# Kernel tuning notes

Hardware: AMD Instinct MI355X
Metric: run time of the kernel (lower is better)

## Reference

```python
import math
import jax, jax.numpy as jnp
from jax import lax

D_MODEL = 1024
BATCH = 8
SEQ = 2048
DEPTH = 2
DEC_BATCH = 128
DEC_SEQ = 1
PAST_LEN = 16384

N_EVEN = (DEPTH + 1) // 2
N_ODD = DEPTH // 2
RMS_EPS = 1e-6
NORM_EPS = 1e-5

RET_HEADS = 4
RET_DK = D_MODEL // RET_HEADS // 2
RET_DV = D_MODEL // RET_HEADS
RET_QK_WIDTH = RET_HEADS * RET_DK
RET_V_WIDTH = RET_HEADS * RET_DV
RET_CHUNK = 128
ROPE_BASE = 10000.0

S5_GROUP = 16
S5_WIDTH = D_MODEL
S5_GROUPS = S5_WIDTH // S5_GROUP
S5_STATE = 64
S5_DT_MIN = 1e-3
S5_DT_MAX = 1e-1

HG_HEAD_DIM = 128
HG_WIDTH = D_MODEL
HG_HEADS = HG_WIDTH // HG_HEAD_DIM
HG_CHUNK = 64

MIX0_WIDTH = RET_V_WIDTH + S5_WIDTH
IN0_WIDTH = 2 * RET_QK_WIDTH + 2 * RET_V_WIDTH + 2 * S5_WIDTH
SPLIT0 = (RET_QK_WIDTH, 2 * RET_QK_WIDTH, 2 * RET_QK_WIDTH + RET_V_WIDTH,
          2 * RET_QK_WIDTH + 2 * RET_V_WIDTH, 2 * RET_QK_WIDTH + 2 * RET_V_WIDTH + S5_WIDTH)
IN1_WIDTH = 4 * HG_WIDTH


def rms_norm(x, w):
    x32 = x.astype(jnp.float32)
    y = x32 * lax.rsqrt(jnp.mean(x32 * x32, axis=-1, keepdims=True) + RMS_EPS)
    return y.astype(x.dtype) * w


def head_group_norm(o, w):
    mu = jnp.mean(o, axis=-1, keepdims=True)
    c = o - mu
    y = c * lax.rsqrt(jnp.mean(c * c, axis=-1, keepdims=True) + NORM_EPS)
    return y.reshape(o.shape[0], o.shape[1], -1) * w.astype(jnp.float32)


def head_rms_norm(o, w):
    y = o * lax.rsqrt(jnp.mean(o * o, axis=-1, keepdims=True) + RMS_EPS)
    return y.reshape(o.shape[0], o.shape[1], -1) * w.astype(jnp.float32)


def rotary(x, pos):
    half = x.shape[-1] // 2
    inv = ROPE_BASE ** (-jnp.arange(half, dtype=jnp.float32) / half)
    ang = pos.astype(jnp.float32)[:, None] * inv[None, :]
    cos = jnp.cos(ang)[None, :, None, :]
    sin = jnp.sin(ang)[None, :, None, :]
    x1, x2 = x[..., :half], x[..., half:]
    return jnp.concatenate([x1 * cos - x2 * sin, x1 * sin + x2 * cos], axis=-1)


def retention(q, k, v, s0):
    bsz, t, nh, _ = q.shape
    dv = v.shape[-1]
    blk = math.gcd(t, RET_CHUNK)
    nblk = t // blk
    log_gamma = jnp.log1p(-jnp.exp2(-5.0 - jnp.arange(nh, dtype=jnp.float32)))
    idx = jnp.arange(blk, dtype=jnp.float32)
    diff = idx[:, None] - idx[None, :]
    decay_mask = jnp.where(diff >= 0, jnp.exp(log_gamma[:, None, None] * jnp.maximum(diff, 0.0)), 0.0)
    q_decay = jnp.exp(log_gamma[:, None] * (idx + 1.0))[:, :, None]
    k_decay = jnp.exp(log_gamma[:, None] * (blk - 1.0 - idx))[:, :, None]
    blk_decay = jnp.exp(log_gamma * blk)[:, None, None]

    def to_blocks(a):
        return a.reshape(bsz, nblk, blk, nh, a.shape[-1]).transpose(1, 0, 3, 2, 4)

    def step(s, inp):
        qb, kb, vb = inp
        scores = jnp.einsum('bhld,bhmd->bhlm', qb, kb) * decay_mask
        o = (jnp.einsum('bhlm,bhme->bhle', scores, vb)
             + jnp.einsum('bhld,bhde->bhle', qb * q_decay, s))
        s = blk_decay * s + jnp.einsum('bhld,bhle->bhde', kb * k_decay, vb)
        return s, o

    s, o = lax.scan(step, s0, (to_blocks(q), to_blocks(k), to_blocks(v)))
    o = o.transpose(1, 0, 3, 2, 4).reshape(bsz, t, nh, dv)
    return o, s


def s5_scan(u, lam_re, lam_im, log_dt, b_re, b_im, c_re, c_im, d_skip, s0_re, s0_im):
    bsz, t, w = u.shape
    f32 = jnp.float32
    lam_re = lam_re.astype(f32); lam_im = lam_im.astype(f32)
    b_re = b_re.astype(f32); b_im = b_im.astype(f32)
    c_re = c_re.astype(f32); c_im = c_im.astype(f32)
    ug = u.reshape(bsz, t, S5_GROUPS, S5_GROUP).transpose(1, 0, 2, 3)
    dt = jnp.exp(log_dt.astype(f32))[:, None]
    mag = jnp.exp(lam_re * dt)
    ang = lam_im * dt
    lb_re = mag * jnp.cos(ang)
    lb_im = mag * jnp.sin(ang)
    nr = lb_re - 1.0
    den = lam_re * lam_re + lam_im * lam_im
    fac_re = (nr * lam_re + lb_im * lam_im) / den
    fac_im = (lb_im * lam_re - nr * lam_im) / den
    bb_re = fac_re[..., None] * b_re - fac_im[..., None] * b_im
    bb_im = fac_re[..., None] * b_im + fac_im[..., None] * b_re
    x_re = jnp.einsum('tbgc,gpc->tbgp', ug, bb_re)
    x_im = jnp.einsum('tbgc,gpc->tbgp', ug, bb_im)
    s0_re = s0_re.astype(f32); s0_im = s0_im.astype(f32)
    x_re = x_re.at[0].add(lb_re * s0_re - lb_im * s0_im)
    x_im = x_im.at[0].add(lb_re * s0_im + lb_im * s0_re)
    a_re = jnp.broadcast_to(lb_re, (t, 1, S5_GROUPS, S5_STATE))
    a_im = jnp.broadcast_to(lb_im, (t, 1, S5_GROUPS, S5_STATE))

    def combine(e1, e2):
        a1r, a1i, b1r, b1i = e1
        a2r, a2i, b2r, b2i = e2
        return (a2r * a1r - a2i * a1i, a2r * a1i + a2i * a1r,
                a2r * b1r - a2i * b1i + b2r, a2r * b1i + a2i * b1r + b2i)

    _, _, h_re, h_im = lax.associative_scan(combine, (a_re, a_im, x_re, x_im), axis=0)
    y = jnp.einsum('tbgp,gcp->tbgc', h_re, c_re) - jnp.einsum('tbgp,gcp->tbgc', h_im, c_im)
    y = y.transpose(1, 0, 2, 3).reshape(bsz, t, w) + d_skip.astype(f32) * u
    return y, h_re[-1], h_im[-1]


def hgrn2_chunkwise(q, log_f, k, i, s0):
    bsz, t, nh, dk = q.shape
    blk = math.gcd(t, HG_CHUNK)
    nblk = t // blk
    causal = jnp.tril(jnp.ones((blk, blk), dtype=bool))[:, :, None]

    def to_blocks(a):
        return a.reshape(bsz, nblk, blk, nh, a.shape[-1]).transpose(1, 0, 3, 2, 4)

    def step(s, inp):
        qb, fb, kb, ib = inp
        cum = jnp.cumsum(fb, axis=2)
        rel = cum[:, :, :, None, :] - cum[:, :, None, :, :]
        wdec = jnp.exp(jnp.where(causal, rel, -jnp.inf))
        att = jnp.einsum('bhld,bhlmd,bhmd->bhlm', qb, wdec, kb)
        o = (jnp.einsum('bhlm,bhme->bhle', att, ib)
             + jnp.einsum('bhld,bhde->bhle', qb * jnp.exp(cum), s))
        last = cum[:, :, -1:, :]
        s = (jnp.exp(last[:, :, 0, :])[..., None] * s
             + jnp.einsum('bhld,bhle->bhde', kb * jnp.exp(last - cum), ib))
        return s, o

    s, o = lax.scan(step, s0, (to_blocks(q), to_blocks(log_f), to_blocks(k), to_blocks(i)))
    o = o.transpose(1, 0, 3, 2, 4).reshape(bsz, t, nh, dk)
    return o, s


def hgrn_lower_bound(p, layer):
    sm = jax.nn.softmax(p.astype(jnp.float32), axis=0)
    return (jnp.cumsum(sm, axis=0) - sm[0])[layer]


def even_mixer(h, pos, s_ret, s5_re0, s5_im0, w_in, gn_w, lam_re, lam_im, log_dt,
               b_re, b_im, c_re, c_im, d_skip, glu_w, glu_b, w_out):
    bsz, t, _ = h.shape
    f32 = jnp.float32
    z = h @ w_in
    q, k, v, g_a, u, g_b = jnp.split(z, SPLIT0, axis=-1)
    q = rotary(q.astype(f32).reshape(bsz, t, RET_HEADS, RET_DK), pos)
    k = rotary(k.astype(f32).reshape(bsz, t, RET_HEADS, RET_DK), pos) * (RET_DK ** -0.5)
    v = v.astype(f32).reshape(bsz, t, RET_HEADS, RET_DV)
    o_ret, s_ret_new = retention(q, k, v, s_ret.astype(f32))
    a_out = head_group_norm(o_ret, gn_w).astype(h.dtype) * jax.nn.silu(g_a)
    y5, s5_re_new, s5_im_new = s5_scan(u.astype(f32), lam_re, lam_im, log_dt, b_re, b_im,
                                       c_re, c_im, d_skip, s5_re0, s5_im0)
    y5 = jax.nn.gelu(y5).astype(h.dtype)
    y5 = y5 * jax.nn.sigmoid(y5 @ glu_w + glu_b)
    b_out = y5 * jax.nn.silu(g_b)
    out = jnp.concatenate([a_out, b_out], axis=-1) @ w_out
    return out, s_ret_new, s5_re_new, s5_im_new


def odd_mixer(h, s_hg, lower_bound, w_in, norm_w, w_out):
    bsz, t, _ = h.shape
    f32 = jnp.float32
    z = h @ w_in
    q, f_raw, i, g = jnp.split(z, 4, axis=-1)
    q = jax.nn.silu(q.astype(f32))
    f_gate = lower_bound + (1.0 - lower_bound) * jax.nn.sigmoid(f_raw.astype(f32))
    log_f = jnp.log(f_gate)
    k = 1.0 - f_gate
    shp = (bsz, t, HG_HEADS, HG_HEAD_DIM)
    o, s_new = hgrn2_chunkwise(q.reshape(shp), log_f.reshape(shp), k.reshape(shp),
                               i.astype(f32).reshape(shp), s_hg.astype(f32))
    o = head_rms_norm(o, norm_w).astype(h.dtype) * jax.nn.silu(g)
    return o @ w_out, s_new


def trunk(x, pos, ret_s, s5r_s, s5i_s, hg_s, weights):
    (norm_w, final_norm_w, w_in0, ret_gn_w, s5_lam_re, s5_lam_im, s5_log_dt, s5_b_re, s5_b_im,
     s5_c_re, s5_c_im, s5_d, s5_glu_w, s5_glu_b, w_out0, w_in1, hg_lower_bounds, hg_norm_w, w_out1) = weights
    new_ret, new_s5r, new_s5i, new_hg = [], [], [], []
    for layer in range(DEPTH):
        h = rms_norm(x, norm_w[layer])
        if layer % 2 == 0:
            e = layer // 2
            mix, sr, s5r, s5i = even_mixer(h, pos, ret_s[e], s5r_s[e], s5i_s[e], w_in0[e], ret_gn_w[e],
                                           s5_lam_re[e], s5_lam_im[e], s5_log_dt[e], s5_b_re[e], s5_b_im[e],
                                           s5_c_re[e], s5_c_im[e], s5_d[e], s5_glu_w[e], s5_glu_b[e], w_out0[e])
            new_ret.append(sr.astype(x.dtype))
            new_s5r.append(s5r.astype(x.dtype))
            new_s5i.append(s5i.astype(x.dtype))
        else:
            o_idx = layer // 2
            lb = hgrn_lower_bound(hg_lower_bounds, layer)
            mix, sh = odd_mixer(h, hg_s[o_idx], lb, w_in1[o_idx], hg_norm_w[o_idx], w_out1[o_idx])
            new_hg.append(sh.astype(x.dtype))
        x = x + mix
    y = rms_norm(x, final_norm_w)
    return y, jnp.stack(new_ret), jnp.stack(new_s5r), jnp.stack(new_s5i), jnp.stack(new_hg)


def setup_inputs(seed: int = 0) -> dict:
    key = jax.random.key(seed)
    ks = jax.random.split(key, 32)
    f32 = jnp.float32

    def nrm(k, shape, scale):
        return jax.random.normal(k, shape, f32) * scale

    n_idx = jnp.arange(S5_STATE, dtype=f32)
    return {
# ... rest of the reference not shown
```

## Files before the change

kernel.hip:

```cpp
#include <hip/hip_runtime.h>
#include <hip/hip_cooperative_groups.h>
#include <cstdio>
namespace cg = cooperative_groups;

#ifndef PH_MAX
#define PH_MAX 13
#endif
#ifndef COOP
#define COOP 1
#endif

typedef unsigned short bf16_t;
typedef short bf16x8 __attribute__((ext_vector_type(8)));
typedef float f32x4 __attribute__((ext_vector_type(4)));
typedef unsigned u32x4 __attribute__((ext_vector_type(4)));
typedef unsigned u32x2 __attribute__((ext_vector_type(2)));
#define LAS __attribute__((address_space(3)))
#define DEVI __device__ __forceinline__

constexpr int TT = 2048, NBP = 8, MP = 16384, MS = 128, DM = 1024;
constexpr size_t MiB = (size_t)1 << 20;
constexpr size_t O_YP = 0, O_YS = 16777216, O_RETP = 16908288, O_RETS = 17956864, O_S5RP = 34734080, O_S5IP = 34766848,
                 O_S5RS = 34799616, O_S5IS = 35323904, O_HGP = 35848192, O_HGS = 36896768;
constexpr size_t WS_WIN0T = 0, WS_BT1 = 10 * MiB, WS_KT = 18 * MiB, WS_WGLUT = 34 * MiB, WS_WOUT0T = 36 * MiB, WS_WIN1T = 40 * MiB,
                 WS_BT2 = 48 * MiB, WS_Q = 60 * MiB, WS_KN = 76 * MiB, WS_VT = 92 * MiB, WS_SGA = 124 * MiB, WS_SGB = 156 * MiB,
                 WS_A2 = 188 * MiB, WS_Y5 = 0, WS_X1B = 60 * MiB, WS_SG1 = 0, WS_Q1 = 96 * MiB, WS_CUM = 128 * MiB, WS_IT = 192 * MiB,
                 WS_HKV = 32 * MiB;
constexpr size_t WS_MISC = 240 * MiB;
constexpr size_t WS_WOUT1T = WS_MISC;
constexpr size_t WS_ROPE = WS_MISC + 2 * MiB;
constexpr size_t WS_SSQ1 = WS_ROPE + 1280 * 1024;
constexpr size_t WS_SSQ2 = WS_SSQ1 + MiB;
constexpr size_t WS_H0S = WS_SSQ2 + MiB;
constexpr size_t WS_ZS = WS_H0S + 512 * 1024;
constexpr size_t WS_Y5S = WS_ZS + 2560 * 1024;
constexpr size_t WS_MIX0S = WS_Y5S + 512 * 1024;
constexpr size_t WS_X1S = WS_MIX0S + MiB;
constexpr size_t WS_X1SB = WS_X1S + 512 * 1024;
constexpr size_t WS_Z1S = WS_X1SB + 512 * 1024;
constexpr size_t WS_O1S = WS_Z1S + 2 * MiB;
constexpr size_t WS_BBG = WS_O1S + 512 * 1024;
constexpr size_t WS_LAM1 = WS_BBG + 512 * 1024;
constexpr size_t WS_LAM16 = WS_LAM1 + 32 * 1024;
constexpr size_t WS_LB = WS_LAM16 + 32 * 1024;
constexpr size_t WS_SSQ1S = WS_LB + 4096;
constexpr size_t WS_SSQ2S = WS_SSQ1S + MiB;
constexpr size_t WS_END = WS_SSQ2S + MiB;
constexpr size_t WS_XCNT = WS_END;
static_assert(WS_XCNT + 1024 <= 256 * MiB, "workspace overflow");

struct Params {
    const float *xp, *xs, *sret, *s5r, *s5i, *shg, *normw, *fnormw, *win0, *gnw, *lamre, *lamim, *logdt, *bre, *bim, *cre, *cim, *s5d,
        *gluw, *glub, *wout0, *win1, *hglb, *hgnw, *wout1;
    float* out;
    char* ws;
    int ph_lo, ph_hi;
};

DEVI bf16_t f2bf(float f) { unsigned u = __float_as_uint(f); u += 0x7FFFu + ((u >> 16) & 1u); return (bf16_t)(u >> 16); }
DEVI float bf2f(bf16_t b) { return __uint_as_float(((unsigned)b) << 16); }
DEVI unsigned pack2(float lo, float hi) { return (unsigned)f2bf(lo) | ((unsigned)f2bf(hi) << 16); }
DEVI float bflo(unsigned w) { return __uint_as_float(w << 16); }
DEVI float bfhi(unsigned w) { return __uint_as_float(w & 0xffff0000u); }
DEVI float sigm(float x) { return 1.f / (1.f + __expf(-x)); }
DEVI float silu_(float x) { return x * sigm(x); }
DEVI float gelu_(float x) { float u = 1.5957691216f * (x + 0.044715f * x * x * x); return x / (1.f + __expf(-u)); }
DEVI u32x2 pack4(f32x4 v) { u32x2 r; r.x = pack2(v[0], v[1]); r.y = pack2(v[2], v[3]); return r; }
DEVI float wave_sum(float v) {
#pragma unroll
    for (int o = 32; o > 0; o >>= 1) v += __shfl_xor(v, o);
    return v;
}
DEVI float grp16_sum(float v) { v += __shfl_xor(v, 1); v += __shfl_xor(v, 2); v += __shfl_xor(v, 4); v += __shfl_xor(v, 8); return v; }
DEVI f32x4 mfma16(bf16x8 a, bf16x8 b, f32x4 c) { return __builtin_amdgcn_mfma_f32_16x16x32_bf16(a, b, c, 0, 0, 0); }
DEVI float row_rstd16(const float* ssq, size_t row) {
    const f32x4 a = *(const f32x4*)(ssq + row * 4), b = *(const f32x4*)(ssq + (MP + row) * 4), c = *(const f32x4*)(ssq + (2 * (size_t)MP + row) * 4), d = *(const f32x4*)(ssq + (3 * (size_t)MP + row) * 4);
    float s = (a[0] + a[1] + a[2] + a[3]) + (b[0] + b[1] + b[2] + b[3]) + (c[0] + c[1] + c[2] + c[3]) + (d[0] + d[1] + d[2] + d[3]);
    return rsqrtf(s * (1.0f / 1024.0f) + 1e-6f);
}

constexpr int BM = 256, BK = 64, HALF = 128, HTB = HALF * BK * 2, NXCD = 8, WGM = 8;
DEVI int lds_byte(int r, int c) { const int st = (r >> 4) * 2 + (c >> 5), rr = r & 15, cc = c & 31, ob = rr * 64 + cc * 2; return st * 1024 + (ob ^ (((ob >> 9) & 1) << 5)); }
DEVI void stage_rc(int b, int& R, int& C) { const int st = b / 1024, sb = b % 1024, swz = sb ^ (((sb >> 9) & 1) << 5); R = (st >> 1) * 16 + swz / 64; C = (st & 1) * 32 + (swz % 64) / 2; }

enum { K_Q = 0, K_K, K_VT, K_GA, K_U, K_GB, K_SIN0, K_E5, K_Y5, K_GLU, K_SGLU, K_OUT0, K_SOUT0, K_Q1, K_F, K_IT, K_G1, K_SIN1, K_OUT1, K_SOUT1 };
enum { L_IN0 = 0, L_IN0S, L_GA, L_GB, L_GLU, L_GLUS, L_OUT0, L_OUT0S, L_IN1, L_IN1S, L_OUT1, L_OUT1S };

struct Unit { const char* a; const char* b; int kind, pm, pn; };

DEVI void static_order(int L, int nM, int nN, int& pm, int& pn) {
    const int nwg = nM * nN; int wgid = L;
    { const int q = nwg / NXCD, r = nwg % NXCD, xcd = wgid % NXCD, off = wgid / NXCD; wgid = (xcd < r ? xcd * (q + 1) : r * (q + 1) + (xcd - r) * q) + off; }
    const int nig = WGM * nN, gid = wgid / nig, fm = gid * WGM, gsz = (nM - fm) < WGM ? (nM - fm) : WGM;
    pm = fm + ((wgid % nig) % gsz); pn = (wgid % nig) / gsz;
}

struct Sched {
    int list, G, c; char* wsp; float* outp;
    DEVI bool next(int i, Unit& u) const {
        const int L = i * G + c; const char* ws = wsp;
        switch (list) {
        case L_IN0: {
            if (L >= 1280) return false; int pm, pn; static_order(L, 64, 20, pm, pn); u.pm = pm; u.pn = pn;
            const char* h0 = (const char*)(outp + O_RETS);
            if (pn >= 4 && pn < 8) { u.kind = K_VT; u.a = ws + WS_WIN0T + (size_t)(1024 + 256 * (pn - 4)) * 2048; u.b = h0 + (size_t)pm * 256 * 2048; }
            else { u.kind = pn < 2 ? K_Q : pn < 4 ? K_K : pn < 12 ? K_GA : pn < 16 ? K_U : K_GB; u.a = h0 + (size_t)pm * 256 * 2048; u.b = ws + WS_WIN0T + (size_t)pn * 256 * 2048; }
            return true; }
        case L_IN0S: if (L >= 20) return false; u.pm = 0; u.pn = L; u.kind = K_SIN0; u.a = ws + WS_H0S; u.b = ws + WS_WIN0T + (size_t)L * 256 * 2048; return true;
        case L_GA: if (L >= 256) return false; u.pm = L & 3; u.pn = L >> 2; u.kind = K_E5; u.a = ws + WS_A2 + ((size_t)(L >> 2) * 1024 + (L & 3) * 256) * 768; u.b = ws + WS_BT1 + (size_t)(L >> 2) * 256 * 512; return true;
        case L_GB: if (L >= 256) return false; u.pm = L & 3; u.pn = L >> 2; u.kind = K_Y5; u.a = ws + WS_A2 + ((size_t)(L >> 2) * 1024 + (L & 3) * 256) * 768; u.b = ws + WS_BT2 + (size_t)(L >> 2) * 256 * 768; return true;
        case L_GLU: { if (L >= 256) return false; int pm, pn; static_order(L, 64, 4, pm, pn); u.pm = pm; u.pn = pn; u.kind = K_GLU; u.a = ws + WS_Y5 + (size_t)pm * 256 * 32; u.b = ws + WS_WGLUT + (size_t)pn * 256 * 2048; return true; }
        case L_GLUS: if (L >= 4) return false; u.pm = 0; u.pn = L; u.kind = K_SGLU; u.a = ws + WS_Y5S; u.b = ws + WS_WGLUT + (size_t)L * 256 * 2048; return true;
        case L_OUT0: { if (L >= 256) return false; int pm, pn; static_order(L, 64, 4, pm, pn); u.pm = pm; u.pn = pn; u.kind = K_OUT0; u.a = (const char*)(outp + O_HGS) + (size_t)pm * 256 * 4096; u.b = ws + WS_WOUT0T + (size_t)pn * 256 * 4096; return true; }
        case L_OUT0S: if (L >= 4) return false; u.pm = 0; u.pn = L; u.kind = K_SOUT0; u.a = ws + WS_MIX0S; u.b = ws + WS_WOUT0T + (size_t)L * 256 * 4096; return true;
        case L_IN1: {
            if (L >= 1024) return false; int pm, pn; static_order(L, 64, 16, pm, pn); u.pm = pm; u.pn = pn;
            if (pn >= 8 && pn < 12) { u.kind = K_IT; u.a = ws + WS_WIN1T + (size_t)(256 * pn) * 2048; u.b = ws + WS_X1B + (size_t)pm * 256 * 2048; }
            else { u.kind = pn < 4 ? K_Q1 : pn < 8 ? K_F : K_G1; u.a = ws + WS_X1B + (size_t)pm * 256 * 2048; u.b = ws + WS_WIN1T + (size_t)pn * 256 * 2048; }
            return true; }
        case L_IN1S: if (L >= 16) return false; u.pm = 0; u.pn = L; u.kind = K_SIN1; u.a = ws + WS_X1SB; u.b = ws + WS_WIN1T + (size_t)L * 256 * 2048; return true;
        case L_OUT1: { if (L >= 256) return false; int pm, pn; static_order(L, 64, 4, pm, pn); u.pm = pm; u.pn = pn; u.kind = K_OUT1; u.a = ws + WS_Q1 + (size_t)pm * 256 * 2048; u.b = ws + WS_WOUT1T + (size_t)pn * 256 * 2048; return true; }
        case L_OUT1S: if (L >= 4) return false; u.pm = 0; u.pn = L; u.kind = K_SOUT1; u.a = ws + WS_O1S; u.b = ws + WS_WOUT1T + (size_t)L * 256 * 2048; return true;
        }
        return false;
    }
};

DEVI void epilogue(const Params& p, const f32x4 (&acc)[2][2][4][2], const Unit& u, int wr, int wc, int fr, int fq) {
    char* ws = p.ws;
    const int kind = u.kind;
    if (kind == K_Q || kind == K_K) {
        const float* rope = (const float*)(ws + WS_ROPE);
        bf16_t* dst = (bf16_t*)(ws + (kind == K_Q ? WS_Q : WS_KN));
        bf16_t* kt = (bf16_t*)(ws + WS_KT);
        const int tq = kind == K_Q ? u.pn : u.pn - 2;
        const float sc = kind == K_Q ? 1.0f : 0.08838834764831845f;
#pragma unroll
        for (int ai = 0; ai < 2; ++ai)
#pragma unroll
            for (int m = 0; m < 4; ++m) {
                const int token = u.pm * 256 + ai * 128 + wr * 64 + m * 16 + fr, pos = token & 2047;
#pragma unroll
                for (int n = 0; n < 2; ++n) {
                    const int w = wc * 32 + n * 16 + fq * 4, hl = w >> 6, j = w & 63, head = 2 * tq + hl;
                    const f32x4 cs = *(const f32x4*)(rope + pos * 128 + j), sn = *(const f32x4*)(rope + pos * 128 + 64 + j);
                    const f32x4 x1 = acc[ai][0][m][n], x2 = acc[ai][1][m][n];
                    const f32x4 y1 = (x1 * cs - x2 * sn) * sc, y2 = (x1 * sn + x2 * cs) * sc;
                    bf16_t* d = dst + (size_t)token * 512 + head * 128 + j;
                    *(u32x2*)d = pack4(y1); *(u32x2*)(d + 64) = pack4(y2);
                    if (kind == K_K) {
                        const int b = token >> 11, t = token & 2047;
                        bf16_t* kk = kt + ((size_t)(b * 4 + head) * 128 + j) * 2048 + t;
#pragma unroll
                        for (int i = 0; i < 4; ++i) { kk[(size_t)i * 2048] = f2bf(y1[i]); kk[(size_t)(64 + i) * 2048] = f2bf(y2[i]); }
                    }
                }
            }
    } else if (kind == K_VT || kind == K_IT) {
        const bool isv = kind == K_VT;
        const float* ssq = (const float*)(ws + WS_SSQ1);
        bf16_t* dst = (bf16_t*)(ws + (isv ? WS_VT : WS_IT));
#pragma unroll
        for (int bj = 0; bj < 2; ++bj)
#pragma unroll
            for (int n = 0; n < 2; ++n) {
                const int token = u.pm * 256 + bj * 128 + wc * 32 + n * 16 + fq * 4, b = token >> 11, t = token & 2047;
                f32x4 rs = {1.f, 1.f, 1.f, 1.f};
                if (!isv) { rs[0] = row_rstd16(ssq, token); rs[1] = row_rstd16(ssq, token + 1); rs[2] = row_rstd16(ssq, token + 2); rs[3] = row_rstd16(ssq, token + 3); }
#pragma unroll
                for (int ai = 0; ai < 2; ++ai)
#pragma unroll
                    for (int m = 0; m < 4; ++m) {
                        const int row = ai * 128 + wr * 64 + m * 16 + fr;
                        size_t off;
                        if (isv) off = ((size_t)(b * 4 + (u.pn - 4)) * 256 + row) * 2048 + t;
                        else { const int eg = (u.pn - 8) * 256 + row; off = ((size_t)(b * 8 + (eg >> 7)) * 128 + (eg & 127)) * 2048 + t; }
                        *(u32x2*)(dst + off) = pack4(acc[ai][bj][m][n] * rs);
                    }
            }
    } else if (kind == K_GA || kind == K_GB || kind == K_U) {
#pragma unroll
        for (int ai = 0; ai < 2; ++ai)
#pragma unroll
            for (int m = 0; m < 4; ++m) {
                const int token = u.pm * 256 + ai * 128 + wr * 64 + m * 16 + fr;
#pragma unroll
                for (int bj = 0; bj < 2; ++bj)
#pragma unroll
                    for (int n = 0; n < 2; ++n) {
                        const int cl = bj * 128 + wc * 32 + n * 16 + fq * 4;
                        f32x4 v = acc[ai][bj][m][n];
                        if (kind == K_U) {
                            const int cu = (u.pn - 12) * 256 + cl, g = cu >> 4, c = cu & 15;
                            bf16_t* d = (bf16_t*)(ws + WS_A2) + ((size_t)g * 1024 + (token >> 4)) * 384 + (token & 15) * 16 + c;
                            *(u32x2*)d = pack4(v);
                        } else {
                            v[0] = silu_(v[0]); v[1] = silu_(v[1]); v[2] = silu_(v[2]); v[3] = silu_(v[3]);
                            bf16_t* d = (bf16_t*)(ws + (kind == K_GA ? WS_SGA : WS_SGB)) + (size_t)token * 1024 + (u.pn - (kind == K_GA ? 8 : 16)) * 256 + cl;
                            *(u32x2*)d = pack4(v);
                        }
                    }
            }
    } else if (kind == K_SIN0) {
        const float* rope = (const float*)(ws + WS_ROPE) + 2048 * 128;
        float* zs = (float*)(ws + WS_ZS);
#pragma unroll
        for (int m = 0; m < 4; ++m) {
            const int row = wr * 64 + m * 16 + fr;
            if (u.pn < 4) {
                const float sc = u.pn < 2 ? 1.0f : 0.08838834764831845f;
#pragma unroll
                for (int n = 0; n < 2; ++n) {
                    const int w = wc * 32 + n * 16 + fq * 4, hl = w >> 6, j = w & 63;
                    const f32x4 cs = *(const f32x4*)(rope + j), sn = *(const f32x4*)(rope + 64 + j);
                    const f32x4 x1 = acc[0][0][m][n], x2 = acc[0][1][m][n];
                    float* d = zs + (size_t)row * 5120 + u.pn * 256 + hl * 128 + j;
                    *(f32x4*)d = (x1 * cs - x2 * sn) * sc; *(f32x4*)(d + 64) = (x1 * sn + x2 * cs) * sc;
                }
            } else {
                const bool gate = (u.pn >= 8 && u.pn < 12) || u.pn >= 16;
#pragma unroll
                for (int bj = 0; bj < 2; ++bj)
#pragma unroll
                    for (int n = 0; n < 2; ++n) {
                        f32x4 v = acc[0][bj][m][n];
                        if (gate) { v[0] = silu_(v[0]); v[1] = silu_(v[1]); v[2] = silu_(v[2]); v[3] = silu_(v[3]); }
                        *(f32x4*)(zs + (size_t)row * 5120 + u.pn * 256 + bj * 128 + wc * 32 + n * 16 + fq * 4) = v;
                    }
            }
        }
    } else if (kind == K_E5) {
        float* e5 = (float*)(p.out + O_HGS);
#pragma unroll
        for (int ai = 0; ai < 2; ++ai)
#pragma unroll
            for (int m = 0; m < 4; ++m) {
                const int row = u.pm * 256 + ai * 128 + wr * 64 + m * 16 + fr;
#pragma unroll
                for (int n = 0; n < 2; ++n) *(f32x4*)(e5 + ((size_t)u.pn * 1024 + row) * 128 + wc * 32 + n * 16 + fq * 4) = acc[ai][0][m][n];
            }
    } else if (kind == K_Y5) {
        const bf16_t* a2 = (const bf16_t*)(ws + WS_A2);
        bf16_t* y5 = (bf16_t*)(ws + WS_Y5);
        const int g = u.pn;
#pragma unroll
        for (int ai = 0; ai < 2; ++ai)
#pragma unroll
            for (int m = 0; m < 4; ++m) {
                const int row = u.pm * 256 + ai * 128 + wr * 64 + m * 16 + fr;
#pragma unroll
                for (int bj = 0; bj < 2; ++bj)
#pragma unroll
                    for (int n = 0; n < 2; ++n) {
                        const int col = bj * 128 + wc * 32 + n * 16 + fq * 4, c = col & 15;
                        const u32x2 uu = *(const u32x2*)(a2 + ((size_t)g * 1024 + row) * 384 + col);
                        const f32x4 dd = *(const f32x4*)(p.s5d + g * 16 + c);
                        f32x4 v = acc[ai][bj][m][n];
                        v[0] = gelu_(v[0] + dd[0] * bflo(uu.x)); v[1] = gelu_(v[1] + dd[1] * bfhi(uu.x));
                        v[2] = gelu_(v[2] + dd[2] * bflo(uu.y)); v[3] = gelu_(v[3] + dd[3] * bfhi(uu.y));
                        *(u32x2*)(y5 + ((size_t)g * 1024 + row) * 256 + col) = pack4(v);
                    }
            }
    } else if (kind == K_GLU || kind == K_SGLU) {
        const bool smp = kind == K_SGLU;
        const bf16_t* y5 = (const bf16_t*)(ws + (smp ? WS_Y5S : WS_Y5));
        const bf16_t* sgb = (const bf16_t*)(ws + WS_SGB);
        const float* zs = (const float*)(ws + WS_ZS);
        bf16_t* mix = smp ? (bf16_t*)(ws + WS_MIX0S) : (bf16_t*)(p.out + O_HGS);
#pragma unroll
        for (int ai = 0; ai < 2; ++ai) {
            if (smp && ai) break;
#pragma unroll
            for (int m = 0; m < 4; ++m) {
                const size_t token = (size_t)u.pm * 256 + ai * 128 + wr * 64 + m * 16 + fr;
#pragma unroll
                for (int bj = 0; bj < 2; ++bj)
#pragma unroll
                    for (int n = 0; n < 2; ++n) {
                        const int col = u.pn * 256 + bj * 128 + wc * 32 + n * 16 + fq * 4;
                        const f32x4 bb = *(const f32x4*)(p.glub + col);
                        const u32x2 yy = smp ? *(const u32x2*)(y5 + token * 1024 + col) : *(const u32x2*)(y5 + ((size_t)(col >> 4) * MP + token) * 16 + (col & 15));
                        f32x4 gg;
                        if (smp) gg = *(const f32x4*)(zs + token * 5120 + 4096 + col);
                        else { const u32x2 t = *(const u32x2*)(sgb + token * 1024 + col); gg[0] = bflo(t.x); gg[1] = bfhi(t.x); gg[2] = bflo(t.y); gg[3] = bfhi(t.y); }
                        f32x4 v = acc[ai][bj][m][n] + bb;
                        v[0] = bflo(yy.x) * sigm(v[0]) * gg[0]; v[1] = bfhi(yy.x) * sigm(v[1]) * gg[1];
                        v[2] = bflo(yy.y) * sigm(v[2]) * gg[2]; v[3] = bfhi(yy.y) * sigm(v[3]) * gg[3];
                        *(u32x2*)(mix + token * 2048 + 1024 + col) = pack4(v);
                    }
            }
        }
    } else if (kind == K_OUT0 || kind == K_SOUT0 || kind == K_OUT1 || kind == K_SOUT1) {
        const bool smp = kind == K_SOUT0 || kind == K_SOUT1, l0 = kind == K_OUT0 || kind == K_SOUT0;
        const float* res = l0 ? (smp ? p.xs : p.xp) : (smp ? (const float*)(ws + WS_X1S) : p.out + O_YP);
        float* dst = l0 ? (smp ? (float*)(ws + WS_X1S) : p.out + O_YP) : (smp ? p.out + O_YS : p.out + O_YP);
        bf16_t* dstb = (bf16_t*)(ws + (smp ? WS_X1SB : WS_X1B));
        float* ssq = (float*)(ws + (l0 ? (smp ? WS_SSQ1S : WS_SSQ1) : (smp ? WS_SSQ2S : WS_SSQ2)));
#pragma unroll
        for (int ai = 0; ai < 2; ++ai) {
            if (smp && ai) break;
#pragma unroll
            for (int m = 0; m < 4; ++m) {
                const size_t token = (size_t)u.pm * 256 + ai * 128 + wr * 64 + m * 16 + fr;
                float s = 0.f;
#pragma unroll
                for (int bj = 0; bj < 2; ++bj)
#pragma unroll
                    for (int n = 0; n < 2; ++n) {
                        const int col = u.pn * 256 + bj * 128 + wc * 32 + n * 16 + fq * 4;
                        const f32x4 v = acc[ai][bj][m][n] + *(const f32x4*)(res + token * 1024 + col);
                        *(f32x4*)(dst + token * 1024 + col) = v;
                        if (l0) *(u32x2*)(dstb + token * 1024 + col) = pack4(v);
                        s += v[0] * v[0] + v[1] * v[1] + v[2] * v[2] + v[3] * v[3];
                    }
                s += __shfl_xor(s, 16); s += __shfl_xor(s, 32);
                if (fq == 0) ssq[((size_t)u.pn * MP + token) * 4 + wc] = s;
            }
        }
    } else if (kind == K_Q1 || kind == K_F || kind == K_G1) {
        const float* ssq = (const float*)(ws + WS_SSQ1);
        const float* lb = (const float*)(ws + WS_LB);
#pragma unroll
        for (int ai = 0; ai < 2; ++ai)
#pragma unroll
            for (int m = 0; m < 4; ++m) {
                const size_t token = (size_t)u.pm * 256 + ai * 128 + wr * 64 + m * 16 + fr;
                const float r = row_rstd16(ssq, token);
#pragma unroll
                for (int bj = 0; bj < 2; ++bj)
#pragma unroll
                    for (int n = 0; n < 2; ++n) {
                        const int cl = (u.pn & 3) * 256 + bj * 128 + wc * 32 + n * 16 + fq * 4;
                        f32x4 v = acc[ai][bj][m][n] * r;
                        if (kind == K_F) {
                            const f32x4 l = *(const f32x4*)(lb + cl);
#pragma unroll
                            for (int i = 0; i < 4; ++i) v[i] = __logf(l[i] + (1.f - l[i]) * sigm(v[i]));
                            *(f32x4*)((float*)(ws + WS_CUM) + token * 1024 + cl) = v;
                        } else {
                            v[0] = silu_(v[0]); v[1] = silu_(v[1]); v[2] = silu_(v[2]); v[3] = silu_(v[3]);
                            *(u32x2*)((bf16_t*)(ws + (kind == K_Q1 ? WS_Q1 : WS_SG1)) + token * 1024 + cl) = pack4(v);
                        }
                    }
            }
    } else if (kind == K_SIN1) {
        const float* ssq = (const float*)(ws + WS_SSQ1S);
        const float* lb = (const float*)(ws + WS_LB);
        float* z1 = (float*)(ws + WS_Z1S);
#pragma unroll
        for (int m = 0; m < 4; ++m) {
            const size_t row = wr * 64 + m * 16 + fr;
            const float r = row_rstd16(ssq, row);
            const int ty = u.pn >> 2;
#pragma unroll
            for (int bj = 0; bj < 2; ++bj)
#pragma unroll
                for (int n = 0; n < 2; ++n) {
                    const int cl = (u.pn & 3) * 256 + bj * 128 + wc * 32 + n * 16 + fq * 4;
                    f32x4 v = acc[0][bj][m][n] * r;
                    if (ty == 1) { const f32x4 l = *(const f32x4*)(lb + cl);
#pragma unroll
                        for (int i = 0; i < 4; ++i) v[i] = l[i] + (1.f - l[i]) * sigm(v[i]); }
                    else if (ty != 2) { v[0] = silu_(v[0]); v[1] = silu_(v[1]); v[2] = silu_(v[2]); v[3] = silu_(v[3]); }
                    *(f32x4*)(z1 + row * 4096 + ty * 1024 + cl) = v;
                }
        }
    }
}

DEVI void gemm_phase(const int TIDX, LAS unsigned char* lds, const int K, const int lda, const int ldb, const bool ga, const Sched S, const Params& P) {
    const int tid = TIDX, wid = __builtin_amdgcn_readfirstlane(tid >> 6), lane = tid & 63, wr = wid >> 2, wc = wid & 3, fr = lane & 15, fq = lane >> 4;
    const int nt = K / BK;
    unsigned voffA[2], voffB[2];
#pragma unroll
    for (int i = 0; i < 2; ++i) { int R, C; stage_rc(tid * 16 + i * 8192, R, C); voffA[i] = ga ? (unsigned)(R * 32 + (C >> 4) * (MP * 32) + (C & 15) * 2) : (unsigned)(R * lda + C) * 2u; voffB[i] = (unsigned)(R * ldb + C) * 2u; }
    const size_t kstep = (size_t)(BK * 2), kstepA = ga ? (size_t)4 * MP * 32 : kstep;
    const size_t hstepA = ga ? (size_t)HALF * 32 : (size_t)HALF * lda * 2, hstepB = (size_t)HALF * ldb * 2;
    const unsigned ldsw = (unsigned)wid * 1024u;
    const int aoff = lds_byte(wr * 64 + fr, fq * 8), boff = lds_byte(wc * 32 + fr, fq * 8);
#define PG8_SA(b, h) (((b) * 2 + (h)) * HTB)
#define PG8_SB(b, h) ((4 + (b) * 2 + (h)) * HTB)
#define PG8_STAGE(bufoff, gbase, voff) do { _Pragma("unroll") for (int _i = 0; _i < 2; ++_i) \
        __builtin_amdgcn_global_load_lds((const unsigned*)((const char*)(gbase) + (voff)[_i]), (LAS unsigned*)(lds + (bufoff) + ldsw + _i * 8192), 16, 0, 0); } while (0)
#define PG8_LDA(dst, b, h) do { _Pragma("unroll") for (int m = 0; m < 4; ++m) _Pragma("unroll") for (int k = 0; k < 2; ++k) dst[m][k] = *(const LAS bf16x8*)(lds + PG8_SA(b, h) + aoff + m * 2048 + k * 1024); } while (0)
#define PG8_LDB(dst, b, h) do { _Pragma("unroll") for (int n = 0; n < 2; ++n) _Pragma("unroll") for (int k = 0; k < 2; ++k) dst[n][k] = *(const LAS bf16x8*)(lds + PG8_SB(b, h) + boff + n * 2048 + k * 1024); } while (0)
#define PG8_MMA(ai, bj, At, Bt) do { __builtin_amdgcn_s_setprio(1); _Pragma("unroll") for (int m = 0; m < 4; ++m) _Pragma("unroll") for (int n = 0; n < 2; ++n) _Pragma("unroll") for (int k = 0; k < 2; ++k) \
        acc[ai][bj][m][n] = __builtin_amdgcn_mfma_f32_16x16x32_bf16(Bt[n][k], At[m][k], acc[ai][bj][m][n], 0, 0, 0); __builtin_amdgcn_s_setprio(0); } while (0)
#define PG8_WAIT_V(n) asm volatile("s_waitcnt vmcnt(" #n ")" ::: "memory")
#define PG8_WAIT_L(n) asm volatile("s_waitcnt lgkmcnt(" #n ")" ::: "memory")
#define PG8_BAR __builtin_amdgcn_s_barrier()
#define PG8_SCHED __builtin_amdgcn_sched_barrier(0)
    Unit cur, nxt; int ui = 0;
    if (!S.next(0, cur)) return;
    f32x4 acc[2][2][4][2];
#pragma unroll
    for (int a = 0; a < 2; ++a)
#pragma unroll
// ... 546 lines not shown
        red[tid] = o;
        __syncthreads();
        float tot = 0.f;
        if (tid < 256) { tot = red[tid] + red[tid + 256]; const float s = wave_sum(tot); if (lane == 0) st[wid] = s; }
        __syncthreads();
        const float mu = (st[0] + st[1] + st[2] + st[3]) * (1.f / 256.f);
        __syncthreads();
        if (tid < 256) { const float dd = tot - mu; const float s = wave_sum(dd * dd); if (lane == 0) st[wid] = s; }
        __syncthreads();
        const float rs = rsqrtf((st[0] + st[1] + st[2] + st[3]) * (1.f / 256.f) + 1e-5f);
        if (tid < 256) mix[(size_t)b * 2048 + h * 256 + e] = f2bf((tot - mu) * rs * p.gnw[h * 256 + e] * zs[(size_t)b * 5120 + 2048 + h * 256 + e]);
    }
}

DEVI void phase_shg(const int TIDX, const int BIDX, float* L, const Params& p) {
    const int tid = TIDX, lane = tid & 63, wid = tid >> 6;
    const float* z1 = (const float*)(p.ws + WS_Z1S); bf16_t* o1s = (bf16_t*)(p.ws + WS_O1S);
    float* qs = L; float* fs = L + 128; float* red = L + 256; float* st = L + 768;
    for (int it = BIDX; it < 1024; it += gridDim.x) {
        const int b = it >> 3, h = it & 7, e = tid & 127, qt = tid >> 7;
        __syncthreads();
        if (tid < 128) qs[tid] = z1[(size_t)b * 4096 + h * 128 + tid]; else if (tid < 256) fs[tid - 128] = z1[(size_t)b * 4096 + 1024 + h * 128 + tid - 128];
        const float iv = z1[(size_t)b * 4096 + 2048 + h * 128 + e];
        __syncthreads();
        const float* s0 = p.shg + ((size_t)it * 128 + qt * 32) * 128 + e; float* so = p.out + O_HGS + ((size_t)it * 128 + qt * 32) * 128 + e;
        float o = 0.f;
#pragma unroll 8
        for (int d = 0; d < 32; ++d) { const float f = fs[qt * 32 + d]; const float s = f * s0[(size_t)d * 128] + (1.f - f) * iv; so[(size_t)d * 128] = s; o += qs[qt * 32 + d] * s; }
        red[tid] = o;
        __syncthreads();
        float tot = 0.f;
        if (tid < 128) { tot = red[tid] + red[tid + 128] + red[tid + 256] + red[tid + 384]; const float s = wave_sum(tot * tot); if (lane == 0) st[wid] = s; }
        __syncthreads();
        const float rs = rsqrtf((st[0] + st[1]) * (1.f / 128.f) + 1e-6f);
        if (tid < 128) o1s[(size_t)b * 1024 + h * 128 + e] = f2bf(tot * rs * p.hgnw[h * 128 + e] * z1[(size_t)b * 4096 + 3072 + h * 128 + e]);
    }
}

DEVI void phase_final(const int TIDX, const int BIDX, const Params& p) {
    const int wid = TIDX >> 6, lane = TIDX & 63;
    for (int row = BIDX * 8 + wid; row < MP + MS; row += gridDim.x * 8) {
        const bool smp = row >= MP; const size_t r = smp ? row - MP : row;
        float* x = p.out + (smp ? O_YS : O_YP) + r * 1024;
        f32x4 v[4]; float s = 0.f;
#pragma unroll
        for (int i = 0; i < 4; ++i) { v[i] = *(const f32x4*)(x + i * 256 + lane * 4); s += v[i][0] * v[i][0] + v[i][1] * v[i][1] + v[i][2] * v[i][2] + v[i][3] * v[i][3]; }
        s = wave_sum(s);
        const float rs = rsqrtf(s * (1.0f / 1024.0f) + 1e-6f);
#pragma unroll
        for (int i = 0; i < 4; ++i) { const f32x4 w = *(const f32x4*)(p.fnormw + i * 256 + lane * 4); *(f32x4*)(x + i * 256 + lane * 4) = v[i] * rs * w; }
    }
}

#define GRID_SYNC() do { asm volatile("s_waitcnt vmcnt(0) lgkmcnt(0)" ::: "memory"); __syncthreads(); if (threadIdx.x == 0) { __builtin_amdgcn_fence(__ATOMIC_RELEASE, ""); asm volatile("s_waitcnt vmcnt(0)" ::: "memory"); } \
    cg::this_grid().sync(); \
    if (threadIdx.x == 0) { __builtin_amdgcn_fence(__ATOMIC_ACQUIRE, ""); asm volatile("s_waitcnt vmcnt(0)" ::: "memory"); } __syncthreads(); } while (0)
constexpr int NPHASE = 13;
__global__ void __launch_bounds__(512, 2) mega(Params p0) {
    extern __shared__ __attribute__((aligned(16))) unsigned char shm[];
    LAS unsigned char* lds = (LAS unsigned char*)shm;
    const int G = gridDim.x;
#define OPQ int oz; asm volatile("s_mov_b32 %0, 0" : "=s"(oz)); int ozv; asm volatile("v_mov_b32 %0, 0" : "=v"(ozv)); \
    Params p = p0; p.ws = p0.ws + oz; p.out = p0.out + oz; const int TIDX = threadIdx.x + ozv, BIDX = blockIdx.x + oz; (void)TIDX; (void)BIDX;
    int my_xcc, my_rank;
    {
        int* sh = (int*)shm;
        if (threadIdx.x == 0) {
            const unsigned x = (unsigned)__builtin_amdgcn_s_getreg((3 << 11) | 20) & 7u;
            sh[0] = (int)x; sh[1] = (int)__hip_atomic_fetch_add((unsigned*)(p0.ws + WS_XCNT) + x * 32, 1u, __ATOMIC_RELAXED, __HIP_MEMORY_SCOPE_AGENT);
        }
        __syncthreads();
        my_xcc = __builtin_amdgcn_readfirstlane(sh[0]); my_rank = __builtin_amdgcn_readfirstlane(sh[1]);
        __syncthreads();
    }
    int gc = blockIdx.x;
    int ph_start = p0.ph_lo;
    if (ph_start == 0) {
        { OPQ phase_prep(TIDX, BIDX, (float*)shm, p); }
#if COOP
        GRID_SYNC();
        {
            bool ok = gridDim.x == 256;
            for (int x = 0; x < 8; ++x) ok = ok && (__hip_atomic_load((unsigned*)(p0.ws + WS_XCNT) + x * 32, __ATOMIC_RELAXED, __HIP_MEMORY_SCOPE_AGENT) == 32u);
            if (ok) gc = my_rank * 8 + my_xcc;
        }
#endif
        ph_start = 1;
    }
    for (int ph = ph_start; ph < p0.ph_hi; ++ph) {
        int la = -1, lb = -1, K = 1024, lda = 1024, ldb = 1024;
        switch (ph) {
        case 1: la = L_IN0; lb = L_IN0S; break;
        case 2: la = L_GA; K = 256; lda = 384; ldb = 256; break;
        case 4: la = L_GB; K = 384; lda = 384; ldb = 384; break;
        case 5: la = L_GLU; lb = L_GLUS; break;
        case 6: la = L_OUT0; lb = L_OUT0S; K = 2048; lda = 2048; ldb = 2048; break;
        case 7: la = L_IN1; lb = L_IN1S; break;
        case 11: la = L_OUT1; lb = L_OUT1S; break;
        default: break;
        }
        for (int jj = 0; jj < 2; ++jj) {
            const int l = jj ? lb : la;
            if (l < 0) continue;
            OPQ
            Sched S; S.list = l; S.G = G; S.c = jj ? G - 1 - gc : gc + oz; S.wsp = p.ws; S.outp = p.out;
            gemm_phase(TIDX, lds, K, lda, ldb, l == L_GLU, S, p);
        }
        __syncthreads();
        switch (ph) {
// ... 46 lines not shown
```

Before: 1.999 ms.

## Batch epilogue loads ahead of compute, use fast intrinsics, slim grid sync

Several unrelated changes land at once. bf16 packing now uses the hardware v_cvt_pk_bf16_f32 instruction, and sigmoid and GELU use the exp2 and rcp intrinsics. Several GEMM epilogues (rope, V/I transposes, S5 GELU, GLU, output residual, HGRN input) now load their operands into registers in batches before the math, so memory latency is exposed fewer times. The GLU path is split into separate sample and prompt branches, and the grid sync drops the explicit release and acquire fences around the cooperative-groups sync. The extra live registers may hurt occupancy, and removing the fences relies on cg::sync providing memory ordering.

```diff
diff --git a/kernel.hip b/kernel.hip
--- a/kernel.hip
+++ b/kernel.hip
@@ -59,12 +59,12 @@
 
 DEVI bf16_t f2bf(float f) { unsigned u = __float_as_uint(f); u += 0x7FFFu + ((u >> 16) & 1u); return (bf16_t)(u >> 16); }
 DEVI float bf2f(bf16_t b) { return __uint_as_float(((unsigned)b) << 16); }
-DEVI unsigned pack2(float lo, float hi) { return (unsigned)f2bf(lo) | ((unsigned)f2bf(hi) << 16); }
+DEVI unsigned pack2(float lo, float hi) { unsigned r; asm("v_cvt_pk_bf16_f32 %0, %1, %2" : "=v"(r) : "v"(lo), "v"(hi)); return r; }
 DEVI float bflo(unsigned w) { return __uint_as_float(w << 16); }
 DEVI float bfhi(unsigned w) { return __uint_as_float(w & 0xffff0000u); }
-DEVI float sigm(float x) { return 1.f / (1.f + __expf(-x)); }
+DEVI float sigm(float x) { return __builtin_amdgcn_rcpf(1.f + __builtin_amdgcn_exp2f(-1.4426950408889634f * x)); }
 DEVI float silu_(float x) { return x * sigm(x); }
-DEVI float gelu_(float x) { float u = 1.5957691216f * (x + 0.044715f * x * x * x); return x / (1.f + __expf(-u)); }
+DEVI float gelu_(float x) { const float u = 1.5957691216f * (x + 0.044715f * x * x * x); return x * __builtin_amdgcn_rcpf(1.f + __builtin_amdgcn_exp2f(-1.4426950408889634f * u)); }
 DEVI u32x2 pack4(f32x4 v) { u32x2 r; r.x = pack2(v[0], v[1]); r.y = pack2(v[2], v[3]); return r; }
 DEVI float wave_sum(float v) {
 #pragma unroll
@@ -136,16 +136,25 @@
         const int tq = kind == K_Q ? u.pn : u.pn - 2;
         const float sc = kind == K_Q ? 1.0f : 0.08838834764831845f;
 #pragma unroll
-        for (int ai = 0; ai < 2; ++ai)
-#pragma unroll
-            for (int m = 0; m < 4; ++m) {
-                const int token = u.pm * 256 + ai * 128 + wr * 64 + m * 16 + fr, pos = token & 2047;
+        for (int ai = 0; ai < 2; ++ai) {
+#pragma unroll
+          for (int mh = 0; mh < 2; ++mh) {
+            f32x4 cs[4][2], sn[4][2];
+#pragma unroll
+            for (int m = mh * 2; m < mh * 2 + 2; ++m)
+#pragma unroll
+                for (int n = 0; n < 2; ++n) {
+                    const int token = u.pm * 256 + ai * 128 + wr * 64 + m * 16 + fr, pos = token & 2047, j = (wc * 32 + n * 16 + fq * 4) & 63;
+                    cs[m][n] = *(const f32x4*)(rope + pos * 128 + j); sn[m][n] = *(const f32x4*)(rope + pos * 128 + 64 + j);
+                }
+#pragma unroll
+            for (int m = mh * 2; m < mh * 2 + 2; ++m) {
+                const int token = u.pm * 256 + ai * 128 + wr * 64 + m * 16 + fr;
 #pragma unroll
                 for (int n = 0; n < 2; ++n) {
                     const int w = wc * 32 + n * 16 + fq * 4, hl = w >> 6, j = w & 63, head = 2 * tq + hl;
-                    const f32x4 cs = *(const f32x4*)(rope + pos * 128 + j), sn = *(const f32x4*)(rope + pos * 128 + 64 + j);
                     const f32x4 x1 = acc[ai][0][m][n], x2 = acc[ai][1][m][n];
-                    const f32x4 y1 = (x1 * cs - x2 * sn) * sc, y2 = (x1 * sn + x2 * cs) * sc;
+                    const f32x4 y1 = (x1 * cs[m][n] - x2 * sn[m][n]) * sc, y2 = (x1 * sn[m][n] + x2 * cs[m][n]) * sc;
                     bf16_t* d = dst + (size_t)token * 512 + head * 128 + j;
                     *(u32x2*)d = pack4(y1); *(u32x2*)(d + 64) = pack4(y2);
                     if (kind == K_K) {
@@ -156,17 +165,28 @@
                     }
                 }
             }
+          }
+        }
     } else if (kind == K_VT || kind == K_IT) {
         const bool isv = kind == K_VT;
         const float* ssq = (const float*)(ws + WS_SSQ1);
         bf16_t* dst = (bf16_t*)(ws + (isv ? WS_VT : WS_IT));
+        f32x4 rsa[2][2];
+#pragma unroll
+        for (int bj = 0; bj < 2; ++bj)
+#pragma unroll
+            for (int n = 0; n < 2; ++n) {
+                const int token = u.pm * 256 + bj * 128 + wc * 32 + n * 16 + fq * 4;
+                f32x4 rs = {1.f, 1.f, 1.f, 1.f};
+                if (!isv) { rs[0] = row_rstd16(ssq, token); rs[1] = row_rstd16(ssq, token + 1); rs[2] = row_rstd16(ssq, token + 2); rs[3] = row_rstd16(ssq, token + 3); }
+                rsa[bj][n] = rs;
+            }
 #pragma unroll
         for (int bj = 0; bj < 2; ++bj)
 #pragma unroll
             for (int n = 0; n < 2; ++n) {
                 const int token = u.pm * 256 + bj * 128 + wc * 32 + n * 16 + fq * 4, b = token >> 11, t = token & 2047;
-                f32x4 rs = {1.f, 1.f, 1.f, 1.f};
-                if (!isv) { rs[0] = row_rstd16(ssq, token); rs[1] = row_rstd16(ssq, token + 1); rs[2] = row_rstd16(ssq, token + 2); rs[3] = row_rstd16(ssq, token + 3); }
+                const f32x4 rs = rsa[bj][n];
 #pragma unroll
                 for (int ai = 0; ai < 2; ++ai)
 #pragma unroll
@@ -243,53 +263,100 @@
         const bf16_t* a2 = (const bf16_t*)(ws + WS_A2);
         bf16_t* y5 = (bf16_t*)(ws + WS_Y5);
         const int g = u.pn;
-#pragma unroll
-        for (int ai = 0; ai < 2; ++ai)
-#pragma unroll
-            for (int m = 0; m < 4; ++m) {
+        f32x4 ddv[2][2];
+#pragma unroll
+        for (int bj = 0; bj < 2; ++bj)
+#pragma unroll
+            for (int n = 0; n < 2; ++n) ddv[bj][n] = *(const f32x4*)(p.s5d + g * 16 + ((bj * 128 + wc * 32 + n * 16 + fq * 4) & 15));
+#pragma unroll
+        for (int ai = 0; ai < 2; ++ai) {
+#pragma unroll
+          for (int mh = 0; mh < 2; ++mh) {
+            u32x2 uv[4][2][2];
+#pragma unroll
+            for (int m = mh * 2; m < mh * 2 + 2; ++m)
+#pragma unroll
+                for (int bj = 0; bj < 2; ++bj)
+#pragma unroll
+                    for (int n = 0; n < 2; ++n) uv[m][bj][n] = *(const u32x2*)(a2 + ((size_t)g * 1024 + u.pm * 256 + ai * 128 + wr * 64 + m * 16 + fr) * 384 + bj * 128 + wc * 32 + n * 16 + fq * 4);
+#pragma unroll
+            for (int m = mh * 2; m < mh * 2 + 2; ++m) {
                 const int row = u.pm * 256 + ai * 128 + wr * 64 + m * 16 + fr;
 #pragma unroll
                 for (int bj = 0; bj < 2; ++bj)
 #pragma unroll
                     for (int n = 0; n < 2; ++n) {
-                        const int col = bj * 128 + wc * 32 + n * 16 + fq * 4, c = col & 15;
-                        const u32x2 uu = *(const u32x2*)(a2 + ((size_t)g * 1024 + row) * 384 + col);
-                        const f32x4 dd = *(const f32x4*)(p.s5d + g * 16 + c);
+                        const int col = bj * 128 + wc * 32 + n * 16 + fq * 4;
+                        const u32x2 uu = uv[m][bj][n]; const f32x4 dd = ddv[bj][n];
                         f32x4 v = acc[ai][bj][m][n];
                         v[0] = gelu_(v[0] + dd[0] * bflo(uu.x)); v[1] = gelu_(v[1] + dd[1] * bfhi(uu.x));
                         v[2] = gelu_(v[2] + dd[2] * bflo(uu.y)); v[3] = gelu_(v[3] + dd[3] * bfhi(uu.y));
                         *(u32x2*)(y5 + ((size_t)g * 1024 + row) * 256 + col) = pack4(v);
                     }
             }
-    } else if (kind == K_GLU || kind == K_SGLU) {
-        const bool smp = kind == K_SGLU;
-        const bf16_t* y5 = (const bf16_t*)(ws + (smp ? WS_Y5S : WS_Y5));
+          }
+        }
+    } else if (kind == K_SGLU) {
+        const bf16_t* y5 = (const bf16_t*)(ws + WS_Y5S);
+        const float* zs = (const float*)(ws + WS_ZS);
+        bf16_t* mix = (bf16_t*)(ws + WS_MIX0S);
+#pragma unroll
+        for (int m = 0; m < 4; ++m) {
+            const size_t token = (size_t)wr * 64 + m * 16 + fr;
+#pragma unroll
+            for (int bj = 0; bj < 2; ++bj)
+#pragma unroll
+                for (int n = 0; n < 2; ++n) {
+                    const int col = u.pn * 256 + bj * 128 + wc * 32 + n * 16 + fq * 4;
+                    const f32x4 bb = *(const f32x4*)(p.glub + col);
+                    const u32x2 yy = *(const u32x2*)(y5 + token * 1024 + col);
+                    const f32x4 gg = *(const f32x4*)(zs + token * 5120 + 4096 + col);
+                    f32x4 v = acc[0][bj][m][n] + bb;
+                    v[0] = bflo(yy.x) * sigm(v[0]) * gg[0]; v[1] = bfhi(yy.x) * sigm(v[1]) * gg[1];
+                    v[2] = bflo(yy.y) * sigm(v[2]) * gg[2]; v[3] = bfhi(yy.y) * sigm(v[3]) * gg[3];
+                    *(u32x2*)(mix + token * 2048 + 1024 + col) = pack4(v);
+                }
+        }
+    } else if (kind == K_GLU) {
+        const bf16_t* y5 = (const bf16_t*)(ws + WS_Y5);
         const bf16_t* sgb = (const bf16_t*)(ws + WS_SGB);
-        const float* zs = (const float*)(ws + WS_ZS);
-        bf16_t* mix = smp ? (bf16_t*)(ws + WS_MIX0S) : (bf16_t*)(p.out + O_HGS);
-#pragma unroll
-        for (int ai = 0; ai < 2; ++ai) {
-            if (smp && ai) break;
-#pragma unroll
-            for (int m = 0; m < 4; ++m) {
+        bf16_t* mix = (bf16_t*)(p.out + O_HGS);
+        f32x4 bbv[2][2];
+#pragma unroll
+        for (int bj = 0; bj < 2; ++bj)
+#pragma unroll
+            for (int n = 0; n < 2; ++n) bbv[bj][n] = *(const f32x4*)(p.glub + u.pn * 256 + bj * 128 + wc * 32 + n * 16 + fq * 4);
+#pragma unroll
+        for (int ai = 0; ai < 2; ++ai)
+#pragma unroll
+          for (int mh = 0; mh < 2; ++mh) {
+            u32x2 yv[4][2][2], gp[4][2][2];
+#pragma unroll
+            for (int m = mh * 2; m < mh * 2 + 2; ++m)
+#pragma unroll
+                for (int bj = 0; bj < 2; ++bj)
+#pragma unroll
+                    for (int n = 0; n < 2; ++n) {
+                        const size_t token = (size_t)u.pm * 256 + ai * 128 + wr * 64 + m * 16 + fr; const int col = u.pn * 256 + bj * 128 + wc * 32 + n * 16 + fq * 4;
+                        yv[m][bj][n] = *(const u32x2*)(y5 + ((size_t)(col >> 4) * MP + token) * 16 + (col & 15));
+                        gp[m][bj][n] = *(const u32x2*)(sgb + token * 1024 + col);
+                    }
+#pragma unroll
+            for (int m = mh * 2; m < mh * 2 + 2; ++m) {
                 const size_t token = (size_t)u.pm * 256 + ai * 128 + wr * 64 + m * 16 + fr;
 #pragma unroll
                 for (int bj = 0; bj < 2; ++bj)
 #pragma unroll
                     for (int n = 0; n < 2; ++n) {
                         const int col = u.pn * 256 + bj * 128 + wc * 32 + n * 16 + fq * 4;
-                        const f32x4 bb = *(const f32x4*)(p.glub + col);
-                        const u32x2 yy = smp ? *(const u32x2*)(y5 + token * 1024 + col) : *(const u32x2*)(y5 + ((size_t)(col >> 4) * MP + token) * 16 + (col & 15));
-                        f32x4 gg;
-                        if (smp) gg = *(const f32x4*)(zs + token * 5120 + 4096 + col);
-                        else { const u32x2 t = *(const u32x2*)(sgb + token * 1024 + col); gg[0] = bflo(t.x); gg[1] = bfhi(t.x); gg[2] = bflo(t.y); gg[3] = bfhi(t.y); }
-                        f32x4 v = acc[ai][bj][m][n] + bb;
-                        v[0] = bflo(yy.x) * sigm(v[0]) * gg[0]; v[1] = bfhi(yy.x) * sigm(v[1]) * gg[1];
-                        v[2] = bflo(yy.y) * sigm(v[2]) * gg[2]; v[3] = bfhi(yy.y) * sigm(v[3]) * gg[3];
+                        const u32x2 yy = yv[m][bj][n], t = gp[m][bj][n];
+                        f32x4 v = acc[ai][bj][m][n] + bbv[bj][n];
+                        v[0] = bflo(yy.x) * sigm(v[0]) * bflo(t.x); v[1] = bfhi(yy.x) * sigm(v[1]) * bfhi(t.x);
+                        v[2] = bflo(yy.y) * sigm(v[2]) * bflo(t.y); v[3] = bfhi(yy.y) * sigm(v[3]) * bfhi(t.y);
                         *(u32x2*)(mix + token * 2048 + 1024 + col) = pack4(v);
                     }
             }
-        }
+          }
     } else if (kind == K_OUT0 || kind == K_SOUT0 || kind == K_OUT1 || kind == K_SOUT1) {
         const bool smp = kind == K_SOUT0 || kind == K_SOUT1, l0 = kind == K_OUT0 || kind == K_SOUT0;
         const float* res = l0 ? (smp ? p.xs : p.xp) : (smp ? (const float*)(ws + WS_X1S) : p.out + O_YP);
@@ -300,7 +367,16 @@
         for (int ai = 0; ai < 2; ++ai) {
             if (smp && ai) break;
 #pragma unroll
-            for (int m = 0; m < 4; ++m) {
+          for (int mh = 0; mh < 2; ++mh) {
+            f32x4 rv[4][2][2];
+#pragma unroll
+            for (int m = mh * 2; m < mh * 2 + 2; ++m)
+#pragma unroll
+                for (int bj = 0; bj < 2; ++bj)
+#pragma unroll
+                    for (int n = 0; n < 2; ++n) rv[m][bj][n] = *(const f32x4*)(res + ((size_t)u.pm * 256 + ai * 128 + wr * 64 + m * 16 + fr) * 1024 + u.pn * 256 + bj * 128 + wc * 32 + n * 16 + fq * 4);
+#pragma unroll
+            for (int m = mh * 2; m < mh * 2 + 2; ++m) {
                 const size_t token = (size_t)u.pm * 256 + ai * 128 + wr * 64 + m * 16 + fr;
                 float s = 0.f;
 #pragma unroll
@@ -308,7 +384,7 @@
 #pragma unroll
                     for (int n = 0; n < 2; ++n) {
                         const int col = u.pn * 256 + bj * 128 + wc * 32 + n * 16 + fq * 4;
-                        const f32x4 v = acc[ai][bj][m][n] + *(const f32x4*)(res + token * 1024 + col);
+                        const f32x4 v = acc[ai][bj][m][n] + rv[m][bj][n];
                         *(f32x4*)(dst + token * 1024 + col) = v;
                         if (l0) *(u32x2*)(dstb + token * 1024 + col) = pack4(v);
                         s += v[0] * v[0] + v[1] * v[1] + v[2] * v[2] + v[3] * v[3];
@@ -316,16 +392,21 @@
                 s += __shfl_xor(s, 16); s += __shfl_xor(s, 32);
                 if (fq == 0) ssq[((size_t)u.pn * MP + token) * 4 + wc] = s;
             }
+          }
         }
     } else if (kind == K_Q1 || kind == K_F || kind == K_G1) {
         const float* ssq = (const float*)(ws + WS_SSQ1);
         const float* lb = (const float*)(ws + WS_LB);
 #pragma unroll
-        for (int ai = 0; ai < 2; ++ai)
+        for (int ai = 0; ai < 2; ++ai) {
+            float rr[4];
+#pragma unroll
+            for (int m = 0; m < 4; ++m) rr[m] = row_rstd16(ssq, (size_t)u.pm * 256 + ai * 128 + wr * 64 + m * 16 + fr);
+            __builtin_amdgcn_sched_barrier(0);
 #pragma unroll
             for (int m = 0; m < 4; ++m) {
                 const size_t token = (size_t)u.pm * 256 + ai * 128 + wr * 64 + m * 16 + fr;
-                const float r = row_rstd16(ssq, token);
+                const float r = rr[m];
 #pragma unroll
                 for (int bj = 0; bj < 2; ++bj)
 #pragma unroll
@@ -343,6 +424,7 @@
                         }
                     }
             }
+        }
     } else if (kind == K_SIN1) {
         const float* ssq = (const float*)(ws + WS_SSQ1S);
         const float* lb = (const float*)(ws + WS_LB);
@@ -995,9 +1077,7 @@
     }
 }
 
-#define GRID_SYNC() do { asm volatile("s_waitcnt vmcnt(0) lgkmcnt(0)" ::: "memory"); __syncthreads(); if (threadIdx.x == 0) { __builtin_amdgcn_fence(__ATOMIC_RELEASE, ""); asm volatile("s_waitcnt vmcnt(0)" ::: "memory"); } \
-    cg::this_grid().sync(); \
-    if (threadIdx.x == 0) { __builtin_amdgcn_fence(__ATOMIC_ACQUIRE, ""); asm volatile("s_waitcnt vmcnt(0)" ::: "memory"); } __syncthreads(); } while (0)
+#define GRID_SYNC() do { asm volatile("s_waitcnt vmcnt(0) lgkmcnt(0)" ::: "memory"); cg::this_grid().sync(); } while (0)
 constexpr int NPHASE = 13;
 __global__ void __launch_bounds__(512, 2) mega(Params p0) {
     extern __shared__ __attribute__((aligned(16))) unsigned char shm[];
```

Measured after the change: 1.787 ms. 1.12x faster.
